# Optimization experiments

Measured on AMD Instinct MI355X. Metric: run time of the kernel, lower is better.

Reference implementation:

```python
import jax, jax.numpy as jnp
from jax import lax

D_MODEL = 1024
BATCH = 4
SEQ = 4096
DEPTH = 2

GRID_W = 64
CTX_LEN = 256
EPS = 1e-6
ROPE_BASE = 10000.0

CONV_CH = 256
CONV_K = 31
RET_HEADS = 4
RET_DK = 64
RET_DV = 64
RET_CHUNK = 64
MLA_HEADS = 8
MLA_Q_RANK = 256
MLA_KV_RANK = 128
MLA_NOPE = 64
MLA_ROPE = 32
MLA_V = 64
D_MIX = CONV_CH + RET_HEADS * RET_DV + MLA_HEADS * MLA_V
PROJ_SIZES = (2 * CONV_CH, RET_HEADS * RET_DK, RET_HEADS * RET_DK, RET_HEADS * RET_DV, RET_HEADS * RET_DV,
              MLA_Q_RANK, MLA_KV_RANK, MLA_ROPE)
D_IN = 2 * CONV_CH + 2 * RET_HEADS * RET_DK + 2 * RET_HEADS * RET_DV + MLA_Q_RANK + MLA_KV_RANK + MLA_ROPE
D_FF = ((8 * D_MODEL // 3 + 255) // 256) * 256
ATTN_BLOCK = 128


def rmsnorm(x, g):
    xf = x.astype(jnp.float32)
    y = xf * lax.rsqrt(jnp.mean(xf * xf, axis=-1, keepdims=True) + EPS)
    return (y * g.astype(jnp.float32)).astype(x.dtype)


def layernorm(x, g, b):
    xf = x.astype(jnp.float32)
    mu = jnp.mean(xf, axis=-1, keepdims=True)
    var = jnp.mean(jnp.square(xf - mu), axis=-1, keepdims=True)
    y = (xf - mu) * lax.rsqrt(var + EPS)
    return (y * g.astype(jnp.float32) + b.astype(jnp.float32)).astype(x.dtype)


def modulate(h, shift, scale):
    return h * (1.0 + scale[:, None, :]) + shift[:, None, :]


def _rotate_half_axis(x, pos):
    f = x.shape[-1] // 2
    inv = ROPE_BASE ** (-jnp.arange(f, dtype=jnp.float32) / f)
    ang = pos.astype(jnp.float32)[:, None] * inv[None, :]
    cos = jnp.cos(ang)[None, :, None, :]
    sin = jnp.sin(ang)[None, :, None, :]
    xf = x.astype(jnp.float32)
    x1, x2 = xf[..., :f], xf[..., f:]
    return jnp.concatenate([x1 * cos - x2 * sin, x1 * sin + x2 * cos], axis=-1).astype(x.dtype)


def rope_2d(x, row, col):
    h = x.shape[-1] // 2
    return jnp.concatenate([_rotate_half_axis(x[..., :h], row), _rotate_half_axis(x[..., h:], col)], axis=-1)


def split_proj(p):
    B, T, _ = p.shape
    parts = []
    off = 0
    for s in PROJ_SIZES:
        parts.append(p[..., off:off + s])
        off += s
    a, q, k, v, g, cq, ckv, kr = parts
    q = q.reshape(B, T, RET_HEADS, RET_DK)
    k = k.reshape(B, T, RET_HEADS, RET_DK) * (RET_DK ** -0.5)
    v = v.reshape(B, T, RET_HEADS, RET_DV)
    return a, q, k, v, g, cq, ckv, kr


def conv_module(a, w_dw, b_dw, ln_g, ln_b):
    u, gt = jnp.split(a, 2, axis=-1)
    y = u * jax.nn.sigmoid(gt)
    y = lax.conv_general_dilated(y, w_dw[:, None, :], window_strides=(1,),
                                 padding=[(CONV_K // 2, CONV_K // 2)],
                                 dimension_numbers=('NWC', 'WIO', 'NWC'),
                                 feature_group_count=CONV_CH) + b_dw
    return jax.nn.silu(layernorm(y, ln_g, ln_b))


def retention_dir(q, k, v, log_g, s0, strict):
    B, T, H, DK = q.shape
    DV = v.shape[-1]
    C = RET_CHUNK
    N = T // C

    def chunks(t):
        return t.astype(jnp.float32).reshape(B, N, C, H, t.shape[-1]).transpose(1, 0, 3, 2, 4)

    qc, kc, vc = chunks(q), chunks(k), chunks(v)
    lg = log_g.astype(jnp.float32)[:, None]
    idx = jnp.arange(C, dtype=jnp.float32)
    diff = idx[:, None] - idx[None, :]
    mask = (diff > 0) if strict else (diff >= 0)
    dmat = jnp.where(mask[None], jnp.exp(lg[:, :, None] * jnp.maximum(diff, 0.0)[None]), 0.0)
    xi = jnp.exp(lg * (idx + 1.0))[:, :, None]
    zeta = jnp.exp(lg * (C - 1.0 - idx))[:, :, None]
    g_chunk = jnp.exp(lg * C)[:, :, None]

    def step(s, inp):
        qi, ki, vi = inp
        inner = jnp.einsum('bhcd,bhmd->bhcm', qi, ki) * dmat
        o = jnp.einsum('bhcm,bhmv->bhcv', inner, vi) + jnp.einsum('bhcd,bhdv->bhcv', qi, s) * xi
        s = s * g_chunk + jnp.einsum('bhmd,bhmv->bhdv', ki * zeta, vi)
        return s, o

    s, o = lax.scan(step, s0, (qc, kc, vc))
    o = o.transpose(1, 0, 3, 2, 4).reshape(B, T, H, DV)
    return o, s


def retention_bidir(q, k, v, log_g, s_fwd, s_bwd):
    o_f, sf = retention_dir(q, k, v, log_g[0], s_fwd, False)
    o_b, sb = retention_dir(q[:, ::-1], k[:, ::-1], v[:, ::-1], log_g[1], s_bwd, True)
    return o_f + o_b[:, ::-1], sf, sb


def retention_final_states(k, v, log_g):
    T = k.shape[1]
    pos = jnp.arange(T, dtype=jnp.float32)
    lg = log_g.astype(jnp.float32)
    wf = jnp.exp(lg[0][None, :] * (T - 1.0 - pos)[:, None])
    wb = jnp.exp(lg[1][None, :] * pos[:, None])
    kf = k.astype(jnp.float32)
    vf = v.astype(jnp.float32)
    sf = jnp.einsum('bthd,th,bthv->bhdv', kf, wf, vf)
    sb = jnp.einsum('bthd,th,bthv->bhdv', kf, wb, vf)
    return sf, sb


def head_groupnorm(o, g):
    B, T, H, DV = o.shape
    mu = jnp.mean(o, axis=-1, keepdims=True)
    var = jnp.mean(jnp.square(o - mu), axis=-1, keepdims=True)
    y = ((o - mu) * lax.rsqrt(var + EPS)).reshape(B, T, H * DV)
    return y * g.astype(jnp.float32)


def mla_q(cq, q_norm_g, w_uq, row, col):
    B, T, _ = cq.shape
    q = (rmsnorm(cq, q_norm_g) @ w_uq).reshape(B, T, MLA_HEADS, MLA_NOPE + MLA_ROPE)
    q_nope, q_rope = q[..., :MLA_NOPE], q[..., MLA_NOPE:]
    if row is not None:
        q_rope = rope_2d(q_rope, row, col)
    return jnp.concatenate([q_nope, q_rope], axis=-1)


def mla_kv(ckv, kr, kv_norm_g, w_ukv, row, col):
    B, T, _ = ckv.shape
    kv = (rmsnorm(ckv, kv_norm_g) @ w_ukv).reshape(B, T, MLA_HEADS, MLA_NOPE + MLA_V)
    k_nope, v = kv[..., :MLA_NOPE], kv[..., MLA_NOPE:]
    kr = kr[:, :, None, :]
    if row is not None:
        kr = rope_2d(kr, row, col)
    k = jnp.concatenate([k_nope, jnp.broadcast_to(kr, (B, T, MLA_HEADS, MLA_ROPE))], axis=-1)
    return k, v


def block_attention(q, k, v):
    B, T, H, dq = q.shape
    dv = v.shape[-1]
    nb = T // ATTN_BLOCK
    scale = dq ** -0.5
    qb = q.reshape(B, nb, ATTN_BLOCK, H, dq).transpose(1, 0, 2, 3, 4)

    def one(qi):
        s = jnp.einsum('bqhd,bkhd->bhqk', qi, k).astype(jnp.float32) * scale
        p = jax.nn.softmax(s, axis=-1).astype(v.dtype)
        return jnp.einsum('bhqk,bkhd->bqhd', p, v)

    o = lax.map(one, qb)
    return o.transpose(1, 0, 2, 3, 4).reshape(B, T, H * dv)


def mixer_out(a, o_ret, g, att, conv_w, conv_b, conv_ln_g, conv_ln_b, ret_gn_g, w_out):
    y_conv = conv_module(a, conv_w, conv_b, conv_ln_g, conv_ln_b)
    y_ret = head_groupnorm(o_ret, ret_gn_g).astype(g.dtype) * jax.nn.silu(g)
    return jnp.concatenate([y_conv, y_ret, att], axis=-1) @ w_out


def swiglu(h, w1, w2):
    u, gt = jnp.split(h @ w1, 2, axis=-1)
    return (jax.nn.silu(gt) * u) @ w2


def setup_inputs(seed: int = 0) -> dict:
    key = jax.random.key(seed)
    ks = iter(jax.random.split(key, 32))
    L = DEPTH

    def nrm(shape, scale):
        return jax.random.normal(next(ks), shape, jnp.float32) * scale

    def gain(n):
        return 1.0 + nrm((L, n), 0.02)

    base = jnp.log1p(-jnp.power(2.0, -5.0 - jnp.arange(RET_HEADS, dtype=jnp.float32)))
    return {
        "x": nrm((BATCH, SEQ, D_MODEL), 1.0),
        "c": nrm((BATCH, D_MODEL), 1.0),
        "ctx": nrm((BATCH, CTX_LEN, D_MODEL), 1.0),
        "c_ctx": nrm((D_MODEL,), 1.0),
        "mod_w": nrm((L, D_MODEL, 6 * D_MODEL), 0.5 * D_MODEL ** -0.5),
        "mod_b": nrm((L, 6 * D_MODEL), 0.02),
        "pre1_g": gain(D_MODEL),
        "post1_g": gain(D_MODEL),
        "pre2_g": gain(D_MODEL),
        "post2_g": gain(D_MODEL),
        "w_in": nrm((L, D_MODEL, D_IN), D_MODEL ** -0.5),
        "conv_w": nrm((L, CONV_K, CONV_CH), CONV_K ** -0.5),
        "conv_b": nrm((L, CONV_CH), 0.02),
        "conv_ln_g": gain(CONV_CH),
        "conv_ln_b": nrm((L, CONV_CH), 0.02),
        "ret_log_decay": base[None, None, :] * jnp.exp(nrm((L, 2, RET_HEADS), 0.1)),
        "ret_gn_g": gain(RET_HEADS * RET_DV),
        "mla_q_norm_g": gain(MLA_Q_RANK),
        "mla_w_uq": nrm((L, MLA_Q_RANK, MLA_HEADS * (MLA_NOPE + MLA_ROPE)), MLA_Q_RANK ** -0.5),
        "mla_kv_norm_g": gain(MLA_KV_RANK),
        "mla_w_ukv": nrm((L, MLA_KV_RANK, MLA_HEADS * (MLA_NOPE + MLA_V)), MLA_KV_RANK ** -0.5),
        "w_out": nrm((L, D_MIX, D_MODEL), D_MIX ** -0.5),
        "ffn_w_in": nrm((L, D_MODEL, 2 * D_FF), D_MODEL ** -0.5),
        "ffn_w_out": nrm((L, D_FF, D_MODEL), D_FF ** -0.5),
    }


def reference(x, c, ctx, c_ctx, mod_w, mod_b, pre1_g, post1_g, pre2_g, post2_g, w_in, conv_w, conv_b,
              conv_ln_g, conv_ln_b, ret_log_decay, ret_gn_g, mla_q_norm_g, mla_w_uq, mla_kv_norm_g, mla_w_ukv,
              w_out, ffn_w_in, ffn_w_out):
    B, T, _ = x.shape
    ROWS = T // GRID_W
    row = jnp.repeat(jnp.arange(ROWS, dtype=jnp.int32), GRID_W)
    col = jnp.tile(jnp.arange(GRID_W, dtype=jnp.int32), ROWS)
    xc = ctx
    for l in range(DEPTH):
        last = l == DEPTH - 1
        sh1, sc1, g1, sh2, sc2, g2 = jnp.split(jax.nn.silu(c) @ mod_w[l] + mod_b[l], 6, axis=-1)
        csh1, csc1, cg1, csh2, csc2, cg2 = jnp.split(jax.nn.silu(c_ctx)[None] @ mod_w[l] + mod_b[l], 6, axis=-1)

        pl = modulate(rmsnorm(x, pre1_g[l]), sh1, sc1) @ w_in[l]
        pc = modulate(rmsnorm(xc, pre1_g[l]), csh1, csc1) @ w_in[l]
        aL, qL, kL, vL, gL, cqL, ckvL, krL = split_proj(pl)
        aC, qC, kC, vC, gC, cqC, ckvC, krC = split_proj(pc)

        lgd = ret_log_decay[l]
        if last:
            sf, sb = retention_final_states(kC, vC, lgd)
        else:
            zeros = jnp.zeros((B, RET_HEADS, RET_DK, RET_DV), jnp.float32)
            oC_ret, sf, sb = retention_bidir(qC, kC, vC, lgd, zeros, zeros)
        oL_ret, _, _ = retention_bidir(rope_2d(qL, row, col), rope_2d(kL, row, col), vL, lgd, sf, sb)

        kmC, vmC = mla_kv(ckvC, krC, mla_kv_norm_g[l], mla_w_ukv[l], None, None)
        kmL, vmL = mla_kv(ckvL, krL, mla_kv_norm_g[l], mla_w_ukv[l], row, col)
        qmL = mla_q(cqL, mla_q_norm_g[l], mla_w_uq[l], row, col)
        attL = block_attention(qmL, jnp.concatenate([kmC, kmL], axis=1), jnp.concatenate([vmC, vmL], axis=1))

        yL = mixer_out(aL, oL_ret, gL, attL, conv_w[l], conv_b[l], conv_ln_g[l], conv_ln_b[l], ret_gn_g[l], w_out[l])
        x = x + g1[:, None, :] * rmsnorm(yL, post1_g[l])
        if not last:
            qmC = mla_q(cqC, mla_q_norm_g[l], mla_w_uq[l], None, None)
            attC = block_attention(qmC, kmC, vmC)
            yC = mixer_out(aC, oC_ret, gC, attC, conv_w[l], conv_b[l], conv_ln_g[l], conv_ln_b[l], ret_gn_g[l], w_out[l])
            xc = xc + cg1[:, None, :] * rmsnorm(yC, post1_g[l])

        hL = swiglu(modulate(rmsnorm(x, pre2_g[l]), sh2, sc2), ffn_w_in[l], ffn_w_out[l])
        x = x + g2[:, None, :] * rmsnorm(hL, post2_g[l])
        if not last:
            hC = swiglu(modulate(rmsnorm(xc, pre2_g[l]), csh2, csc2), ffn_w_in[l], ffn_w_out[l])
            xc = xc + cg2[:, None, :] * rmsnorm(hC, post2_g[l])
    return x
```

## Files before the change

kernel.hip:

```cpp
#include <hip/hip_runtime.h>
#include <hip/hip_cooperative_groups.h>
#include <stdint.h>
#include <cstdio>
namespace cg = cooperative_groups;

typedef unsigned short bf16_t;
typedef __attribute__((ext_vector_type(8))) short bf16x8;
typedef __attribute__((ext_vector_type(16))) float f32x16;
typedef __attribute__((ext_vector_type(4))) unsigned u32x4;

#define DEV __device__ __forceinline__
#define MFMA(a, b, c) __builtin_amdgcn_mfma_f32_32x32x16_bf16((a), (b), (c), 0, 0, 0)

constexpr int DM = 1024;
constexpr int NB = 4;
constexpr int SEQ = 4096;
constexpr int CTXL = 256;
constexpr int NL = NB * SEQ;
constexpr int NC = NB * CTXL;
constexpr int MR = NL + NC;
constexpr int DIN = 1952;
constexpr int PST = 2048;
constexpr int DFF = 2816;
constexpr int SKV = CTXL + SEQ;
// ... 394 lines not shown
    a = bflo(u.w); ss += a * a; a = bfhi(u.w); ss += a * a;
  }
  ss += __shfl_xor(ss, 1);
  float* sf = (float*)smem;
  if (half == 0) sf[row] = rsqrtf(ss / (float)K + EPSF);
  __syncthreads();
  rs0 = sf[wm * 64 + r];
  rs1 = sf[wm * 64 + 32 + r];
  __syncthreads();
}

DEV void mla_q_tile(const Params& p, int mt, int nt, unsigned char* smem) {
  const int lane = otid() & 63, w = otid() >> 6;
  const int wm = w & 1, wn = w >> 1, r = lane & 31, hh = lane >> 5;
  const bf16_t* P = (const bf16_t*)(p.ws + OFF_P);
  const int m0 = mt * 128, n0 = nt * 128;
  const float* RSP = (const float*)(p.ws + OFF_RSP);
  float4 ra[2], rb[2];
#pragma unroll
  for (int mi = 0; mi < 2; mi++) {
    const float* rp = RSP + (size_t)(m0 + wm * 64 + mi * 32 + r) * 12;
    ra[mi] = *(const float4*)(rp);
    rb[mi] = *(const float4*)(rp + 4);
  }
  f32x16 acc[2][2];
  gemm_main(P + 1536, PST, (const bf16_t*)(p.ws + WT_UQ), 256, 4, m0, n0, smem, acc);
  float rs[2];
#pragma unroll
  for (int mi = 0; mi < 2; mi++)
    rs[mi] = rsqrtf((ra[mi].x + ra[mi].y + ra[mi].z + ra[mi].w + rb[mi].x + rb[mi].y + rb[mi].z + rb[mi].w) * (1.f / 256.f) + EPSF);
  const float2* tab8 = (const float2*)(p.ws + OFF_TAB8);
  bf16_t* QM = (bf16_t*)(p.ws + OFF_QM);
  bf16_t* QC = (bf16_t*)(p.ws + OFF_QC);
  const float qscale = 0.10206207261596575f * 1.4426950408889634f;
#pragma unroll
  for (int ni = 0; ni < 2; ni++)
#pragma unroll
    for (int mi = 0; mi < 2; mi++) {
      const int hq = nt, off = wn * 64 + ni * 32;
      if (off >= 96) continue;
      const int m = m0 + wm * 64 + mi * 32 + r;
      const bool lat = m < NL;
      const int t = m & 4095;
      f32x16 v = acc[ni][mi];
      const float sc = rs[mi] * qscale;
#pragma unroll
      for (int i = 0; i < 16; i++) v[i] *= sc;
      if (off == 64 && lat) {
#pragma unroll
        for (int g = 0; g < 2; g++) {
          const int pos = g ? (t & 63) : (t >> 6);
#pragma unroll
          for (int e = 0; e < 4; e++) {
            const int rg = 8 * g + e;
            const float2 cs = tab8[pos * 8 + e + 4 * hh];
            const float x1 = v[rg], x2 = v[rg + 4];
            v[rg] = x1 * cs.x - x2 * cs.y;
            v[rg + 4] = x1 * cs.y + x2 * cs.x;
          }
        }
      }
      bf16_t* dst;
      if (lat) {
        const int b = m >> 12;
        dst = QM + ((size_t)(b * 8 + hq) * SEQ + t) * 96 + off + 4 * hh;
      } else {
        const int mc = m - NL;
        const int b = mc >> 8, s = mc & 255;
        dst = QC + ((size_t)(b * 8 + hq) * CTXL + s) * 96 + off + 4 * hh;
      }
#pragma unroll
      for (int q = 0; q < 4; q++) store4(dst + 8 * q, v[4 * q], v[4 * q + 1], v[4 * q + 2], v[4 * q + 3]);
    }
}

DEV void mla_kv_tile(const Params& p, int mt, int nt, unsigned char* smem) {
  const int tid = otid(), lane = tid & 63, w = tid >> 6;
  const int wm = w & 1, wn = w >> 1, r = lane & 31, hh = lane >> 5;
  const bf16_t* P = (const bf16_t*)(p.ws + OFF_P);
  bf16_t* KM = (bf16_t*)(p.ws + OFF_KM);
  bf16_t* VT = (bf16_t*)(p.ws + OFF_VT);
  const int m0 = mt * 128, n0 = nt * 128;
  const int hk = nt;
  {
    const int row = tid >> 1, half = tid & 1;
    const int m = m0 + row;
    int b, spos;
    if (m < NL) { b = m >> 12; spos = CTXL + (m & 4095); } else { const int mc = m - NL; b = mc >> 8; spos = mc & 255; }
    const uint4* src = (const uint4*)(P + (size_t)m * PST + 1920 + half * 16);
    uint4* dst = (uint4*)(KM + ((size_t)(b * 8 + hk) * SKV + spos) * 96 + 64 + half * 16);
    const uint4 a = src[0], c = src[1];
    dst[0] = a;
    dst[1] = c;
  }
  const float* RSP = (const float*)(p.ws + OFF_RSP);
  float4 rc[2];
#pragma unroll
  for (int mi = 0; mi < 2; mi++) rc[mi] = *(const float4*)(RSP + (size_t)(m0 + wm * 64 + mi * 32 + r) * 12 + 8);
  f32x16 acc[2][2];
  gemm_main(P + 1792, PST, (const bf16_t*)(p.ws + WT_UKV), 128, 2, m0, n0, smem, acc);
  float rs[2];
#pragma unroll
  for (int mi = 0; mi < 2; mi++) rs[mi] = rsqrtf((rc[mi].x + rc[mi].y + rc[mi].z + rc[mi].w) * (1.f / 128.f) + EPSF);
#pragma unroll
  for (int ni = 0; ni < 2; ni++)
#pragma unroll
    for (int mi = 0; mi < 2; mi++) {
      const int m = m0 + wm * 64 + mi * 32 + r;
      int b, spos;
      if (m < NL) { b = m >> 12; spos = CTXL + (m & 4095); } else { const int mc = m - NL; b = mc >> 8; spos = mc & 255; }
      f32x16 v = acc[ni][mi];
#pragma unroll
      for (int i = 0; i < 16; i++) v[i] *= rs[mi];
      if (wn == 0) {
        bf16_t* dst = KM + ((size_t)(b * 8 + hk) * SKV + spos) * 96 + ni * 32 + 4 * hh;
#pragma unroll
        for (int q = 0; q < 4; q++) store4(dst + 8 * q, v[4 * q], v[4 * q + 1], v[4 * q + 2], v[4 * q + 3]);
      } else {
        bf16_t* dst = VT + ((size_t)(b * 8 + hk) * 64 + ni * 32) * SKV + spos;
#pragma unroll
        for (int rg = 0; rg < 16; rg += 2) {
          const unsigned u = cvtpk(v[rg], v[rg + 1]);
          const size_t o0 = (size_t)nloc(rg, hh) * SKV;
          dst[o0] = (bf16_t)(u & 0xffff);
          dst[o0 + SKV] = (bf16_t)(u >> 16);
        }
      }
    }
}

template <int QT>
DEV void attn_task(const Params& p, int b, int hq, int q0, bool isctx, int nkeys, unsigned char* smem) {
  const int tid = otid(), lane = tid & 63, w = tid >> 6;
  const int r = lane & 31, hh = lane >> 5;
  const bf16_t* Qb = isctx ? (const bf16_t*)(p.ws + OFF_QC) + (size_t)(b * 8 + hq) * CTXL * 96
                           : (const bf16_t*)(p.ws + OFF_QM) + (size_t)(b * 8 + hq) * SEQ * 96;
  const bf16_t* Kb = (const bf16_t*)(p.ws + OFF_KM) + (size_t)(b * 8 + hq) * SKV * 96;
  const bf16_t* Vb = (const bf16_t*)(p.ws + OFF_VT) + (size_t)(b * 8 + hq) * 64 * SKV;
  bf16_t* CAT = (bf16_t*)(p.ws + OFF_CAT);
  const int qw0 = q0 + w * (32 * QT);
  bf16x8 qf[QT][6];
#pragma unroll
  for (int qt = 0; qt < QT; qt++)
#pragma unroll
    for (int s = 0; s < 6; s++) qf[qt][s] = *(const bf16x8*)(Qb + (size_t)(qw0 + qt * 32 + r) * 96 + 16 * s + 8 * hh);
  f32x16 O[2][QT];
  float mrow[QT], lrow[QT];
#pragma unroll
  for (int qt = 0; qt < QT; qt++) {
    zero16(O[0][qt]);
    zero16(O[1][qt]);
    mrow[qt] = -1e30f;
    lrow[qt] = 0.f;
  }
  const int vdv0 = tid >> 3, vc = tid & 7;
  const int kap = (r & 0x13) | ((r & 4) << 1) | ((r & 8) >> 1);
  const int ntiles = nkeys >> 6;
  uint4 rk0, rk1, rk2, rv0, rv1;
  const bf16_t* vg0 = Vb + (size_t)vdv0 * SKV + vc * 8;
  const bf16_t* vg1 = Vb + (size_t)(vdv0 + 32) * SKV + vc * 8;
  {
    const uint4* kg = (const uint4*)(Kb);
    rk0 = kg[tid];
    rk1 = kg[tid + 256];
    rk2 = kg[tid + 512];
    rv0 = *(const uint4*)(vg0);
    rv1 = *(const uint4*)(vg1);
  }
  int kwo0, kwo1, kwo2;
  {
    int ci = tid, key = ci / 12, c = ci - key * 12;
    kwo0 = key * 208 + c * 16;
    ci = tid + 256; key = ci / 12; c = ci - key * 12;
    kwo1 = key * 208 + c * 16;
    ci = tid + 512; key = ci / 12; c = ci - key * 12;
    kwo2 = key * 208 + c * 16;
  }
  const int vwo = vdv0 * 128 + ((vc ^ ((vdv0 >> 1) & 7)) << 4);
  *(uint4*)(smem + kwo0) = rk0;
  *(uint4*)(smem + kwo1) = rk1;
  *(uint4*)(smem + kwo2) = rk2;
  *(uint4*)(smem + 13312 + vwo) = rv0;
  *(uint4*)(smem + 13312 + vwo + 4096) = rv1;
// ... 52 lines not shown
          O[1][qt][i] *= alpha;
        }
      }
      const float mcur = mrow[qt];
      float sum = 0.f;
#pragma unroll
      for (int mt = 0; mt < 2; mt++)
#pragma unroll
        for (int i = 0; i < 16; i++) {
          const float pv = __builtin_amdgcn_exp2f(S[mt][qt][i] - mcur);
          S[mt][qt][i] = pv;
          sum += pv;
        }
      lrow[qt] += sum;
#pragma unroll
      for (int ks = 0; ks < 4; ks++) {
        const int mt = ks >> 1, o = 8 * (ks & 1);
        u32x4 u;
        u.x = cvtpk(S[mt][qt][o + 0], S[mt][qt][o + 1]);
        u.y = cvtpk(S[mt][qt][o + 2], S[mt][qt][o + 3]);
        u.z = cvtpk(S[mt][qt][o + 4], S[mt][qt][o + 5]);
        u.w = cvtpk(S[mt][qt][o + 6], S[mt][qt][o + 7]);
        pf[qt][ks] = __builtin_bit_cast(bf16x8, u);
      }
    }
#pragma unroll
    for (int ks = 0; ks < 4; ks++) {
      const int ch = ((2 * ks + hh) ^ rsw) << 4;
      const bf16x8 v0 = *(const bf16x8*)(Vl + r * 128 + ch);
      const bf16x8 v1 = *(const bf16x8*)(Vl + (32 + r) * 128 + ch);
#pragma unroll
      for (int qt = 0; qt < QT; qt++) {
        O[0][qt] = MFMA(v0, pf[qt][ks], O[0][qt]);
        O[1][qt] = MFMA(v1, pf[qt][ks], O[1][qt]);
      }
    }
    if (kt + 1 < ntiles) {
      unsigned char* nb = smem + (cur ^ 1) * 21504;
      *(uint4*)(nb + kwo0) = rk0;
      *(uint4*)(nb + kwo1) = rk1;
      *(uint4*)(nb + kwo2) = rk2;
      *(uint4*)(nb + 13312 + vwo) = rv0;
      *(uint4*)(nb + 13312 + vwo + 4096) = rv1;
    }
    __syncthreads();
  }
#pragma unroll
  for (int qt = 0; qt < QT; qt++) {
    const float lt = lrow[qt] + __shfl_xor(lrow[qt], 32);
    const float inv = 1.f / lt;
    const int qi = qw0 + qt * 32 + r;
    const int m = isctx ? (NL + b * CTXL + qi) : (b * SEQ + qi);
#pragma unroll
    for (int dvt = 0; dvt < 2; dvt++) {
      bf16_t* dst = CAT + (size_t)m * DM + 512 + hq * 64 + dvt * 32 + 4 * hh;
#pragma unroll
      for (int q = 0; q < 4; q++)
        store4(dst + 8 * q, O[dvt][qt][4 * q] * inv, O[dvt][qt][4 * q + 1] * inv, O[dvt][qt][4 * q + 2] * inv,
               O[dvt][qt][4 * q + 3] * inv);
    }
  }
}

DEV int chunk_rowbase(int b, int cidx) { return cidx < 4 ? NL + b * CTXL + cidx * 64 : b * SEQ + (cidx - 4) * 64; }

DEV void ret_local_task(const Params& p, int b, int cidx, int h) {
  const int lane = otid() & 63, w = otid() >> 6;
  const int r = lane & 31, hh = lane >> 5;
  const int dvh = w & 1, dkh = w >> 1;
  const int rowbase = chunk_rowbase(b, cidx);
  const bf16_t* VRT = (const bf16_t*)(p.ws + OFF_VRT);
  const bf16_t* KTF = (const bf16_t*)(p.ws + OFF_KTF);
  const bf16_t* KTB = (const bf16_t*)(p.ws + OFF_KTB);
  float* UB = (float*)(p.ws + OFF_UBUF);
  const bf16_t* arow = VRT + (size_t)(h * 64 + dvh * 32 + r) * MR + rowbase + 8 * hh;
  const size_t boff = (size_t)(h * 64 + dkh * 32 + r) * MR + rowbase + 8 * hh;
  bf16x8 va[4], kf[4], kb[4];
#pragma unroll
  for (int s = 0; s < 4; s++) {
    va[s] = *(const bf16x8*)(arow + 16 * s);
    kf[s] = *(const bf16x8*)(KTF + boff + 16 * s);
    kb[s] = *(const bf16x8*)(KTB + boff + 16 * s);
  }
  f32x16 uf, ub;
  zero16(uf);
  zero16(ub);
#pragma unroll
  for (int s = 0; s < 4; s++) {
    uf = MFMA(va[s], kf[s], uf);
    ub = MFMA(va[s], kb[s], ub);
  }
#pragma unroll
  for (int dir = 0; dir < 2; dir++) {
    float* Up = UB + ((((size_t)dir * 4 + b) * 4 + h) * 68 + cidx) * 4096 + (dvh * 32) * 64 + dkh * 32 + r;
#pragma unroll
    for (int rg = 0; rg < 16; rg++) Up[nloc(rg, hh) * 64] = dir == 0 ? uf[rg] : ub[rg];
  }
}

DEV void ret_scan_elem(const Params& p, int l) {
  const int gid = blockIdx.x * 256 + otid();
  const float* __restrict__ UB = (const float*)(p.ws + OFF_UBUF);
  bf16_t* __restrict__ ST = (bf16_t*)(p.ws + OFF_ST);
  for (int idx = gid; idx < 32 * 4096; idx += gridDim.x * 256) {
    const int e = idx & 4095, dbh = idx >> 12;
    const int dir = dbh >> 4, h = dbh & 3;
    const float g64 = __expf(p.ret_log_decay[l * 8 + dir * 4 + h] * 64.f);
    const float* Up = UB + (size_t)dbh * 68 * 4096 + e;
    bf16_t* Sp = ST + (size_t)dbh * 68 * 4096 + e;
    float u[68];
#pragma unroll
    for (int c = 0; c < 68; c++) u[c] = Up[(size_t)c * 4096];
    float sv[68];
    float S = 0.f;
    if (dir == 0) {
#pragma unroll
      for (int c = 0; c < 68; c++) {
        sv[c] = S;
        S = S * g64 + u[c];
      }
    } else {
#pragma unroll
      for (int c = 3; c >= 0; c--) {
        sv[c] = S;
        S = S * g64 + u[c];
      }
#pragma unroll
      for (int c = 67; c >= 4; c--) {
        sv[c] = S;
        S = S * g64 + u[c];
      }
    }
#pragma unroll
    for (int c = 0; c < 68; c++) Sp[(size_t)c * 4096] = (bf16_t)(cvtpk(sv[c], sv[c]) & 0xffff);
  }
}

DEV void ret_out_task(const Params& p, int l, int b, int cidx, int hp) {
  const int lane = otid() & 63, w = otid() >> 6;
  const int r = lane & 31, hh = lane >> 5;
  const int h = hp * 2 + (w >> 1), jh = w & 1;
  const int rowbase = chunk_rowbase(b, cidx);
  const bf16_t* P = (const bf16_t*)(p.ws + OFF_P);
  const bf16_t* VRT = (const bf16_t*)(p.ws + OFF_VRT);
  const bf16_t* ST = (const bf16_t*)(p.ws + OFF_ST);
  bf16_t* CAT = (bf16_t*)(p.ws + OFF_CAT);
  const int kap = (r & 0x13) | ((r & 4) << 1) | ((r & 8) >> 1);
  const int j = jh * 32 + r;
  const size_t mrow = (size_t)(rowbase + j);
  bf16x8 qf[4];
#pragma unroll
  for (int s = 0; s < 4; s++) qf[s] = *(const bf16x8*)(P + mrow * PST + 512 + h * 64 + 16 * s + 8 * hh);
  bf16x8 kfr[2][4];
#pragma unroll
  for (int mt = 0; mt < 2; mt++)
#pragma unroll
    for (int s = 0; s < 4; s++)
      kfr[mt][s] = *(const bf16x8*)(P + (size_t)(rowbase + mt * 32 + kap) * PST + 768 + h * 64 + 16 * s + 8 * hh);
  bf16x8 vfr[4][2];
#pragma unroll
  for (int ks = 0; ks < 4; ks++)
#pragma unroll
    for (int dvt = 0; dvt < 2; dvt++)
      vfr[ks][dvt] = *(const bf16x8*)(VRT + (size_t)(h * 64 + dvt * 32 + r) * MR + rowbase + 16 * ks + 8 * hh);
  __builtin_amdgcn_sched_barrier(0);
  f32x16 X[2];
// ... 248 lines not shown
#pragma unroll
      for (int u = 0; u < 2; u++)
#pragma unroll
        for (int i = 0; i < 4; i++)
          ss[u] += xv[u][i].x * xv[u][i].x + xv[u][i].y * xv[u][i].y + xv[u][i].z * xv[u][i].z + xv[u][i].w * xv[u][i].w;
      ss[0] = wave_sum(ss[0]);
      ss[1] = wave_sum(ss[1]);
#pragma unroll
      for (int u = 0; u < 2; u++) {
        const float rs = rsqrtf(ss[u] * (1.f / 1024.f) + EPSF);
#pragma unroll
        for (int i = 0; i < 4; i++) {
          const int col = lane * 4 + 256 * i;
          const float4 g = prg[i];
          const float4 sh = shv[i];
          const float4 sc = scv[i];
          store4(Abuf + (size_t)(m + u) * DM + col, xv[u][i].x * rs * g.x * (1.f + sc.x) + sh.x,
                 xv[u][i].y * rs * g.y * (1.f + sc.y) + sh.y, xv[u][i].z * rs * g.z * (1.f + sc.z) + sh.z,
                 xv[u][i].w * rs * g.w * (1.f + sc.w) + sh.w);
        }
      }
    }
  }
}

DEV void wconv_task(const float* src, int K, int N, bf16_t* dst, int tile, int mode, const float* kscale, unsigned char* smem) {
  const int tid = otid();
  const int nkt = K >> 6;
  const int kt = tile % nkt, ntile = tile / nkt;
  const int k0 = kt * 64, n0 = ntile * 64;
  float* ts = (float*)smem;
  const int nn = tid & 63, kk0 = tid >> 6;
  const int nd = n0 + nn;
  int sc = nd;
  if (mode == 2) {
    const int g = nd >> 6, wi = nd & 63;
    sc = wi < 32 ? g * 32 + wi : DFF + g * 32 + (wi - 32);
  }
  if (mode == 3) {
    const int hq = nd >> 7, wi = nd & 127;
    sc = wi < 96 ? hq * 96 + wi : N;
  }
  const bool valid = sc < N;
  const int scc = valid ? sc : 0;
  float lv[16];
#pragma unroll
  for (int i = 0; i < 16; i++) lv[i] = src[(size_t)(k0 + kk0 + 4 * i) * N + scc];
#pragma unroll
  for (int i = 0; i < 16; i++) {
    const int kk = kk0 + 4 * i;
    float v = valid ? lv[i] : 0.f;
    if (kscale) v *= kscale[k0 + kk];
    ts[kk * 65 + nn] = v;
  }
  __syncthreads();
  const int np = tid >> 2, kq = tid & 3;
  float vals[16];
#pragma unroll
  for (int e = 0; e < 16; e++) vals[e] = ts[(kq * 16 + e) * 65 + np];
  uint4 o0, o1;
  o0.x = cvtpk(vals[0], vals[1]); o0.y = cvtpk(vals[2], vals[3]); o0.z = cvtpk(vals[4], vals[5]); o0.w = cvtpk(vals[6], vals[7]);
  o1.x = cvtpk(vals[8], vals[9]); o1.y = cvtpk(vals[10], vals[11]); o1.z = cvtpk(vals[12], vals[13]); o1.w = cvtpk(vals[14], vals[15]);
  uint4* dp = (uint4*)(dst + (size_t)(n0 + np) * K + k0 + kq * 16);
  dp[0] = o0;
  dp[1] = o1;
  __syncthreads();
}

constexpr int WC_WIN = 16 * 32, WC_WOUT = 16 * 16, WC_FIN = 16 * 88, WC_FOUT = 44 * 16, WC_UQ = 4 * 16, WC_UKV = 2 * 16;
constexpr int WC_TOTAL = WC_WIN + WC_WOUT + WC_FIN + WC_FOUT + WC_UQ + WC_UKV;

DEV void wconv_dispatch(const Params& p, int l, int t, unsigned char* smem) {
  if (t < WC_WIN) { wconv_task(p.w_in + (size_t)l * 1024 * DIN, 1024, DIN, (bf16_t*)(p.ws + WT_WIN), t, 0, nullptr, smem); return; }
  t -= WC_WIN;
  if (t < WC_WOUT) { wconv_task(p.w_out + (size_t)l * 1024 * 1024, 1024, 1024, (bf16_t*)(p.ws + WT_WOUT), t, 0, nullptr, smem); return; }
  t -= WC_WOUT;
  if (t < WC_FIN) { wconv_task(p.ffn_w_in + (size_t)l * 1024 * 5632, 1024, 5632, (bf16_t*)(p.ws + WT_FIN), t, 2, nullptr, smem); return; }
  t -= WC_FIN;
  if (t < WC_FOUT) { wconv_task(p.ffn_w_out + (size_t)l * DFF * 1024, DFF, 1024, (bf16_t*)(p.ws + WT_FOUT), t, 0, nullptr, smem); return; }
  t -= WC_FOUT;
  if (t < WC_UQ) { wconv_task(p.mla_w_uq + (size_t)l * 256 * 768, 256, 768, (bf16_t*)(p.ws + WT_UQ), t, 3, p.mla_q_norm_g + l * 256, smem); return; }
  t -= WC_UQ;
  wconv_task(p.mla_w_ukv + (size_t)l * 128 * 1024, 128, 1024, (bf16_t*)(p.ws + WT_UKV), t, 0, p.mla_kv_norm_g + l * 128, smem);
}

DEV void mod_task(const Params& p, int task, unsigned char* smem) {
  const int tid = otid();
  const int l = task / 96, cgp = task % 96, col0 = cgp * 64;
  float* sv = (float*)smem;
#pragma unroll
  for (int j = 0; j < 16; j++) {
    const int i = tid + 256 * j;
    sv[i] = siluf(p.c[i]);
  }
#pragma unroll
  for (int j = 0; j < 4; j++) {
    const int i = tid + 256 * j;
    sv[4096 + i] = siluf(p.c_ctx[i]);
  }
  __syncthreads();
  const int col = tid & 63, kg = tid >> 6;
  float a0 = 0.f, a1 = 0.f, a2 = 0.f, a3 = 0.f, a4 = 0.f;
  const float* wp = p.mod_w + ((size_t)l * 1024 + kg * 256) * 6144 + col0 + col;
  for (int kb = 0; kb < 256; kb += 32) {
    float wv[32];
#pragma unroll
    for (int i = 0; i < 32; i++) wv[i] = wp[(size_t)(kb + i) * 6144];
    __builtin_amdgcn_sched_barrier(0);
#pragma unroll
    for (int i = 0; i < 32; i++) {
      const int kk = kg * 256 + kb + i;
      a0 += sv[kk] * wv[i];
      a1 += sv[1024 + kk] * wv[i];
      a2 += sv[2048 + kk] * wv[i];
      a3 += sv[3072 + kk] * wv[i];
      a4 += sv[4096 + kk] * wv[i];
    }
  }
  float* red = sv + 5120;
  red[(kg * 5 + 0) * 64 + col] = a0;
  red[(kg * 5 + 1) * 64 + col] = a1;
  red[(kg * 5 + 2) * 64 + col] = a2;
  red[(kg * 5 + 3) * 64 + col] = a3;
  red[(kg * 5 + 4) * 64 + col] = a4;
  __syncthreads();
  float* modv = (float*)(p.ws + OFF_MODV);
  for (int i = tid; i < 320; i += 256) {
    const int mb = i >> 6, cc = i & 63;
    float s = 0.f;
#pragma unroll
    for (int g = 0; g < 4; g++) s += red[(g * 5 + mb) * 64 + cc];
    modv[(size_t)(l * 5 + mb) * 6144 + col0 + cc] = s + p.mod_b[l * 6144 + col0 + cc];
  }
  __syncthreads();
}

DEV void tab_task(const Params& p) {
  float2* tab16 = (float2*)(p.ws + OFF_TAB16);
  float2* tab8 = (float2*)(p.ws + OFF_TAB8);
  for (int i = otid(); i < 1024 + 512; i += 256) {
    if (i < 1024) {
      const int pos = i >> 4, f = i & 15;
      const float inv = __builtin_amdgcn_exp2f(-(float)f * (13.287712379549449f / 16.f));
      const float ang = (float)pos * inv;
      tab16[i] = make_float2(__cosf(ang), __sinf(ang));
    } else {
      const int ii = i - 1024;
      const int pos = ii >> 3, f = ii & 7;
      const float inv = __builtin_amdgcn_exp2f(-(float)f * (13.287712379549449f / 8.f));
      const float ang = (float)pos * inv;
      tab8[ii] = make_float2(__cosf(ang), __sinf(ang));
    }
  }
}


#define XB_TMO      128
#define XB_XCNT(j)  (256  + 64 * (j))
#define XB_XSUB(j)  (1280 + 64 * (j))
#define XB_XGEN(j)  (2304 + 64 * (j))
#define XB_TOP      3328
#define XB_TOPGEN   3392
#define XCD_BAR_WORDS 3456
#define XB_SPIN_CAP (1u << 20)
DEV unsigned xb_ld(unsigned* p) { return __hip_atomic_load(p, __ATOMIC_RELAXED, __HIP_MEMORY_SCOPE_AGENT); }
DEV unsigned xb_add(unsigned* p, unsigned v) { return __hip_atomic_fetch_add(p, v, __ATOMIC_RELAXED, __HIP_MEMORY_SCOPE_AGENT); }
DEV unsigned xb_xcc_id() { return (unsigned)__builtin_amdgcn_s_getreg((3 << 11) | 20) & 0xFu; }
#define XB_SPIN(cond, bar) do { unsigned _sp = 0; while (cond) { __builtin_amdgcn_s_sleep(1); \
    if ((++_sp & 255u) == 0u) { if (xb_ld(&(bar)[XB_TMO])) break; if (_sp > XB_SPIN_CAP) { atomicAdd(&(bar)[XB_TMO], 1u); break; } } } } while (0)
struct XcdBarrier { unsigned* bar; unsigned x; unsigned nloc, nx; };
DEV void xcd_barrier_complete(unsigned* bar, unsigned x, unsigned& nloc, unsigned& nx) {
  const unsigned G = gridDim.x * gridDim.y * gridDim.z;
  unsigned sum, cnt, mine, sp = 0u;
  for (;;) {
    sum = 0u; cnt = 0u; mine = 0u;
#pragma unroll
    for (unsigned j = 0; j < 16; ++j) { const unsigned c = xb_ld(&bar[XB_XCNT(j)]); sum += c; cnt += (c > 0u) ? 1u : 0u; mine = (j == x) ? c : mine; }
    if (sum == G) break;
    __builtin_amdgcn_s_sleep(1);
    if ((++sp & 255u) == 0u) { if (xb_ld(&bar[XB_TMO])) break; if (sp > XB_SPIN_CAP) { atomicAdd(&bar[XB_TMO], 1u); break; } }
  }
  nloc = mine > 0u ? mine : 1u; nx = cnt > 0u ? cnt : 1u;
}
DEV void xcd_barrier(XcdBarrier& b) {
  asm volatile("s_waitcnt vmcnt(0)" ::: "memory");
  __syncthreads();
  if (otid() == 0) {
    unsigned* bar = b.bar;
    __builtin_amdgcn_s_waitcnt(0);
    if (b.nloc == 0u) xcd_barrier_complete(bar, b.x, b.nloc, b.nx);
    const unsigned nloc = b.nloc, nx = b.nx;
    const unsigned old = xb_add(&bar[XB_XSUB(b.x)], 1u);
    const unsigned gen = old / nloc;
    if (old + 1u == (gen + 1u) * nloc) {
      __builtin_amdgcn_fence(__ATOMIC_RELEASE, "agent");
      asm volatile("s_waitcnt vmcnt(0)" ::: "memory");
      const unsigned og = xb_add(&bar[XB_TOP], 1u);
      const unsigned tg = og / nx;
      if (og + 1u == (tg + 1u) * nx) xb_add(&bar[XB_TOPGEN], 1u);
      else XB_SPIN(xb_ld(&bar[XB_TOPGEN]) == tg, bar);
      __builtin_amdgcn_fence(__ATOMIC_ACQUIRE, "agent");
      xb_add(&bar[XB_XGEN(b.x)], 1u);
      asm volatile("s_waitcnt vmcnt(0)" ::: "memory");
    } else {
      XB_SPIN(xb_ld(&bar[XB_XGEN(b.x)]) == gen, bar);
      __builtin_amdgcn_fence(__ATOMIC_ACQUIRE, "agent");
      asm volatile("s_waitcnt vmcnt(0)" ::: "memory");
    }
  }
  b.nloc = __builtin_amdgcn_readfirstlane(b.nloc);
  b.nx = __builtin_amdgcn_readfirstlane(b.nx);
  __syncthreads();
}

constexpr int ATT_QT = 1;
constexpr int ATT_QB = 128 * ATT_QT;

DEV void run_phase(const Params& pin, int ph, unsigned char* smem) {
  Params p = pin;
  {
    size_t zoff;
    asm volatile("s_mov_b64 %0, 0" : "=s"(zoff));
    p.ws = pin.ws + zoff;
  }
  const int bid = blockIdx.x, nb = gridDim.x;
  float* modv = (float*)(p.ws + OFF_MODV);
  float* XC = (float*)(p.ws + OFF_XC);
  bf16_t* ABUF = (bf16_t*)(p.ws + OFF_ABUF);
  bf16_t* YB = (bf16_t*)(p.ws + OFF_Y);
  if (ph == 0) {
    const int total = WC_TOTAL + 192 + 1;
    for (int t = bid; t < total; t += nb) {
      if (t < 192) mod_task(p, t, smem);
      else if (t == 192) tab_task(p);
      else wconv_dispatch(p, 0, t - 193, smem);
    }
    return;
  }
  if (ph == 1) {
    row_phase(p, MR, p.x, p.ctx, nullptr, nullptr, nullptr, 0, nullptr, nullptr, p.pre1_g, modv, 0, 1, ABUF);
    return;
  }
  const int l = (ph - 2) / 10;
  int k = (ph - 2) % 10;
  if (k == 2) { ret_scan_elem(p, l); return; }
  if (k > 2) k -= 1;
  const bool last = (l == 1);
  const int MT_ALL = MR / 128, MT_ACT = last ? NL / 128 : MR / 128;
  switch (k) {
    case 0: {
      const int total = MT_ALL * 16;
      for (int t = bid; t < total; t += nb) {
        const int mt = t % MT_ALL, nt = t / MT_ALL;
        f32x16 acc[2][2];
        gemm_main(ABUF, DM, (const bf16_t*)(p.ws + WT_WIN), DM, 16, mt * 128, nt * 128, smem, acc);
        epi_win(p, l, acc, mt * 128, nt * 128, smem);
      }
    } break;
    case 1: {
      const int nconv = (last ? NL : MR) / 32;
      const int nloc_t = 4 * 68 * 4;
      const int total = nloc_t + nconv;
      for (int t = bid; t < total; t += nb) {
        if (t < nloc_t) ret_local_task(p, (t >> 2) & 3, t >> 4, t & 3);
        else conv_task(p, l, t - nloc_t, smem);
      }
    } break;
    case 2: {
      const int nq = MT_ACT * 8, nkv = MT_ALL * 8;
      const int nret = (last ? 64 : 68) * 4 * 2;
      const int total = nq + nkv + nret;
      for (int t = bid; t < total; t += nb) {
        if (t < nq) mla_q_tile(p, t % MT_ACT, t / MT_ACT, smem);
        else if (t < nq + nkv) { const int u = t - nq; mla_kv_tile(p, u % MT_ALL, u / MT_ALL, smem); }
        else {
          const int u = t - nq - nkv;
          const int hp = u & 1, bb = (u >> 1) & 3, cc = u >> 3;
          ret_out_task(p, l, bb, last ? cc + 4 : cc, hp);
        }
      }
    } break;
    case 3: {
      const int nlat = 32 * (SEQ / ATT_QB);
      const int nctx = last ? 0 : 32 * (CTXL / ATT_QB);
      const int total = nlat + nctx;
      for (int t = bid; t < total; t += nb) {
        if (t < nlat) {
          const int bh = t % 32, qb = t / 32;
          attn_task<ATT_QT>(p, bh >> 3, bh & 7, qb * ATT_QB, false, SKV, smem);
        } else {
          const int u = t - nlat;
          const int bh = u % 32, qb = u / 32;
          attn_task<ATT_QT>(p, bh >> 3, bh & 7, qb * ATT_QB, true, CTXL, smem);
        }
      }
    } break;
    case 4: {
      const int total = MT_ACT * 8;
      for (int t = bid; t < total; t += nb) {
        const int mt = t % MT_ACT, nt = t / MT_ACT;
        f32x16 acc[2][2];
        gemm_main((const bf16_t*)(p.ws + OFF_CAT), DM, (const bf16_t*)(p.ws + WT_WOUT), DM, 16, mt * 128, nt * 128, smem, acc);
        epi_plain(acc, YB, DM, mt * 128, nt * 128, smem);
      }
    } break;
    case 5: {
      const float* ml = modv + (size_t)l * 5 * 6144;
      row_phase(p, last ? NL : MR, l == 0 ? p.x : p.out, l == 0 ? p.ctx : XC, YB, p.post1_g + l * DM, ml, 2, p.out, XC,
                p.pre2_g + l * DM, ml, 3, 4, ABUF);
    } break;
    case 6: {
      const int total = MT_ACT * 44;
      for (int t = bid; t < total; t += nb) {
        const int mt = t % MT_ACT, nt = t / MT_ACT;
        f32x16 acc[2][2];
        gemm_main(ABUF, DM, (const bf16_t*)(p.ws + WT_FIN), DM, 16, mt * 128, nt * 128, smem, acc);
        epi_swiglu(acc, (bf16_t*)(p.ws + OFF_ACT), mt * 128, nt * 128, smem);
      }
    } break;
    case 7: {
      const int total = MT_ACT * 8;
      for (int t = bid; t < total; t += nb) {
        const int mt = t % MT_ACT, nt = t / MT_ACT;
        f32x16 acc[2][2];
        gemm_main((const bf16_t*)(p.ws + OFF_ACT), DFF, (const bf16_t*)(p.ws + WT_FOUT), DFF, 44, mt * 128, nt * 128, smem, acc);
        epi_plain(acc, YB, DM, mt * 128, nt * 128, smem);
      }
    } break;
    case 8: {
      const float* ml = modv + (size_t)l * 5 * 6144;
      if (!last) {
        for (int t = bid; t < WC_TOTAL; t += nb) wconv_dispatch(p, 1, t, smem);
        const float* mn = modv + (size_t)(l + 1) * 5 * 6144;
        row_phase(p, MR, p.out, XC, YB, p.post2_g + l * DM, ml, 5, p.out, XC, p.pre1_g + (l + 1) * DM, mn, 0, 1, ABUF);
      } else {
        row_phase(p, NL, p.out, XC, YB, p.post2_g + l * DM, ml, 5, p.out, XC, nullptr, nullptr, 0, 0, nullptr);
      }
    } break;
  }
}

__global__ void __launch_bounds__(256, 2) mega_kernel(Params p) {
  __shared__ __attribute__((aligned(16))) unsigned char smem[65536];
  XcdBarrier xb;
  xb.bar = (unsigned*)(p.ws + OFF_BAR);
  xb.x = xb_xcc_id();
  xb.nloc = 0u;
  xb.nx = 0u;
  if (threadIdx.x == 0) (void)xb_add(&xb.bar[XB_XCNT(xb.x)], 1u);
  for (int ph = p.ph_lo; ph < p.ph_hi; ph++) {
    run_phase(p, ph, smem);
    if (ph + 1 < p.ph_hi) xcd_barrier(xb);
#ifdef PROBE_DUP_RAW
    if (ph >= 2 && (ph - 2) % 10 == PROBE_DUP_RAW) { run_phase(p, ph, smem); xcd_barrier(xb); }
#endif
  }
}

extern "C" void kernel_launch(void* const* d_in, const int* in_sizes, int n_in, void* d_out, int out_size, void* d_ws,
                              size_t ws_size, hipStream_t stream) {
  static int grid_blocks = 0;
  if (!grid_blocks) {
    int dev = 0, cus = 0, per_cu = 0;
    hipGetDevice(&dev);
    hipDeviceGetAttribute(&cus, hipDeviceAttributeMultiprocessorCount, dev);
    hipOccupancyMaxActiveBlocksPerMultiprocessor(&per_cu, mega_kernel, 256, 0);
    if (per_cu > 2) per_cu = 2;
    if (per_cu < 1) per_cu = 1;
    grid_blocks = cus * per_cu;
  }
  Params p{};
  const float** pp = (const float**)&p;
  for (int i = 0; i < 24; i++) pp[i] = (const float*)d_in[i];
  p.out = (float*)d_out;
  p.ws = (unsigned char*)d_ws;
#ifndef SPLIT_LAUNCH
#define SPLIT_LAUNCH 0
#endif
#if SPLIT_LAUNCH
  for (int ph = 0; ph < 22; ph++) {
    p.ph_lo = ph;
    p.ph_hi = ph + 1;
    void* args[] = {&p};
    hipError_t e = hipLaunchCooperativeKernel((void*)mega_kernel, dim3(grid_blocks), dim3(256), args, 0, stream);
    if (e != hipSuccess) fprintf(stderr, "cooperative launch failed: %s (grid %d)\n", hipGetErrorString(e), grid_blocks);
  }
#else
  p.ph_lo = 0;
  p.ph_hi = 22;
  hipMemsetAsync((unsigned char*)d_ws + OFF_BAR, 0, XCD_BAR_WORDS * 4, stream);
  void* args[] = {&p};
  hipError_t e = hipLaunchCooperativeKernel((void*)mega_kernel, dim3(grid_blocks), dim3(256), args, 0, stream);
  if (e != hipSuccess) fprintf(stderr, "cooperative launch failed: %s (grid %d)\n", hipGetErrorString(e), grid_blocks);
#endif
}

__global__ void __launch_bounds__(256, 2) regalloc_anchor_kernel(Params p) {
  __shared__ __attribute__((aligned(16))) unsigned char smem[65536];
  attn_task<ATT_QT>(p, blockIdx.x, blockIdx.y, 0, false, SKV, smem);
}
```

Before: 2.026 ms.

## Spread weight conversions into idle tail slots of GEMM phases

```diff
diff --git a/kernel.hip b/kernel.hip
--- a/kernel.hip
+++ b/kernel.hip
@@ -500,6 +500,8 @@
   bf16_t* VT = (bf16_t*)(p.ws + OFF_VT);
   const int m0 = mt * 128, n0 = nt * 128;
   const int hk = nt;
+  uint4 kr_a, kr_c;
+  uint4* kr_dst;
   {
     const int row = tid >> 1, half = tid & 1;
     const int m = m0 + row;
@@ -507,9 +509,9 @@
     if (m < NL) { b = m >> 12; spos = CTXL + (m & 4095); } else { const int mc = m - NL; b = mc >> 8; spos = mc & 255; }
     const uint4* src = (const uint4*)(P + (size_t)m * PST + 1920 + half * 16);
     uint4* dst = (uint4*)(KM + ((size_t)(b * 8 + hk) * SKV + spos) * 96 + 64 + half * 16);
-    const uint4 a = src[0], c = src[1];
-    dst[0] = a;
-    dst[1] = c;
+    kr_a = src[0];
+    kr_c = src[1];
+    kr_dst = dst;
   }
   const float* RSP = (const float*)(p.ws + OFF_RSP);
   float4 rc[2];
@@ -517,6 +519,8 @@
   for (int mi = 0; mi < 2; mi++) rc[mi] = *(const float4*)(RSP + (size_t)(m0 + wm * 64 + mi * 32 + r) * 12 + 8);
   f32x16 acc[2][2];
   gemm_main(P + 1792, PST, (const bf16_t*)(p.ws + WT_UKV), 128, 2, m0, n0, smem, acc);
+  kr_dst[0] = kr_a;
+  kr_dst[1] = kr_c;
   float rs[2];
 #pragma unroll
   for (int mi = 0; mi < 2; mi++) rs[mi] = rsqrtf((rc[mi].x + rc[mi].y + rc[mi].z + rc[mi].w) * (1.f / 128.f) + EPSF);
@@ -735,6 +739,7 @@
     kf[s] = *(const bf16x8*)(KTF + boff + 16 * s);
     kb[s] = *(const bf16x8*)(KTB + boff + 16 * s);
   }
+  __builtin_amdgcn_sched_barrier(0);
   f32x16 uf, ub;
   zero16(uf);
   zero16(ub);
@@ -1149,6 +1154,58 @@
   if (t < WC_UQ) { wconv_task(p.mla_w_uq + (size_t)l * 256 * 768, 256, 768, (bf16_t*)(p.ws + WT_UQ), t, 3, p.mla_q_norm_g + l * 256, smem); return; }
   t -= WC_UQ;
   wconv_task(p.mla_w_ukv + (size_t)l * 128 * 1024, 128, 1024, (bf16_t*)(p.ws + WT_UKV), t, 0, p.mla_kv_norm_g + l * 128, smem);
+}
+
+DEV void wconv_one(const Params& p, int which, int l, int t, unsigned char* smem) {
+  switch (which) {
+    case 0: wconv_task(p.w_in + (size_t)l * 1024 * DIN, 1024, DIN, (bf16_t*)(p.ws + WT_WIN), t, 0, nullptr, smem); break;
+    case 1: wconv_task(p.w_out + (size_t)l * 1024 * 1024, 1024, 1024, (bf16_t*)(p.ws + WT_WOUT), t, 0, nullptr, smem); break;
+    case 2: wconv_task(p.ffn_w_in + (size_t)l * 1024 * 5632, 1024, 5632, (bf16_t*)(p.ws + WT_FIN), t, 2, nullptr, smem); break;
+    case 3: wconv_task(p.ffn_w_out + (size_t)l * DFF * 1024, DFF, 1024, (bf16_t*)(p.ws + WT_FOUT), t, 0, nullptr, smem); break;
+    case 4: wconv_task(p.mla_w_uq + (size_t)l * 256 * 768, 256, 768, (bf16_t*)(p.ws + WT_UQ), t, 3, p.mla_q_norm_g + l * 256, smem); break;
+    default: wconv_task(p.mla_w_ukv + (size_t)l * 128 * 1024, 128, 1024, (bf16_t*)(p.ws + WT_UKV), t, 0, p.mla_kv_norm_g + l * 128, smem); break;
+  }
+}
+constexpr int WSET_N0 = WC_WIN;
+constexpr int WSET_N1 = WC_WOUT + WC_UQ + WC_UKV;
+constexpr int WSET_N2 = WC_FIN + WC_FOUT;
+constexpr int WSET_N3 = WC_WIN + WC_UQ + WC_UKV + WC_WOUT + WC_FIN;
+constexpr int WSET_N4 = WC_FOUT;
+DEV void wconv_set(const Params& p, int set, int t, unsigned char* smem) {
+  if (set == 0) { wconv_one(p, 0, 0, t, smem); return; }
+  if (set == 1) {
+    if (t < WC_WOUT) { wconv_one(p, 1, 0, t, smem); return; }
+    t -= WC_WOUT;
+    if (t < WC_UQ) { wconv_one(p, 4, 0, t, smem); return; }
+    wconv_one(p, 5, 0, t - WC_UQ, smem);
+    return;
+  }
+  if (set == 2) {
+    if (t < WC_FIN) { wconv_one(p, 2, 0, t, smem); return; }
+    wconv_one(p, 3, 0, t - WC_FIN, smem);
+    return;
+  }
+  if (set == 3) {
+    if (t < WC_WIN) { wconv_one(p, 0, 1, t, smem); return; }
+    t -= WC_WIN;
+    if (t < WC_UQ) { wconv_one(p, 4, 1, t, smem); return; }
+    t -= WC_UQ;
+    if (t < WC_UKV) { wconv_one(p, 5, 1, t, smem); return; }
+    t -= WC_UKV;
+    if (t < WC_WOUT) { wconv_one(p, 1, 1, t, smem); return; }
+    wconv_one(p, 2, 1, t - WC_WOUT, smem);
+    return;
+  }
+  wconv_one(p, 3, 1, t, smem);
+}
+
+DEV void wconv_tail(const Params& p, int set, int nconv, int ntile, unsigned char* smem) {
+  const int nb = gridDim.x, bid = blockIdx.x;
+  const int rem = ntile % nb;
+  if (rem == 0) { for (int j = bid; j < nconv; j += nb) wconv_set(p, set, j, smem); return; }
+  if (bid < rem) return;
+  const int nidle = nb - rem;
+  for (int j = bid - rem; j < nconv; j += nidle) wconv_set(p, set, j, smem);
 }
 
 DEV void mod_task(const Params& p, int task, unsigned char* smem) {
@@ -1296,11 +1353,11 @@
   bf16_t* ABUF = (bf16_t*)(p.ws + OFF_ABUF);
   bf16_t* YB = (bf16_t*)(p.ws + OFF_Y);
   if (ph == 0) {
-    const int total = WC_TOTAL + 192 + 1;
+    const int total = WSET_N0 + 192 + 1;
     for (int t = bid; t < total; t += nb) {
       if (t < 192) mod_task(p, t, smem);
       else if (t == 192) tab_task(p);
-      else wconv_dispatch(p, 0, t - 193, smem);
+      else wconv_set(p, 0, t - 193, smem);
     }
     return;
   }
@@ -1323,6 +1380,7 @@
         gemm_main(ABUF, DM, (const bf16_t*)(p.ws + WT_WIN), DM, 16, mt * 128, nt * 128, smem, acc);
         epi_win(p, l, acc, mt * 128, nt * 128, smem);
       }
+      wconv_tail(p, last ? 4 : 1, last ? WSET_N4 : WSET_N1, total, smem);
     } break;
     case 1: {
       const int nconv = (last ? NL : MR) / 32;
@@ -1370,6 +1428,7 @@
         gemm_main((const bf16_t*)(p.ws + OFF_CAT), DM, (const bf16_t*)(p.ws + WT_WOUT), DM, 16, mt * 128, nt * 128, smem, acc);
         epi_plain(acc, YB, DM, mt * 128, nt * 128, smem);
       }
+      if (!last) wconv_tail(p, 2, WSET_N2, total, smem);
     } break;
     case 5: {
       const float* ml = modv + (size_t)l * 5 * 6144;
@@ -1393,11 +1452,11 @@
         gemm_main((const bf16_t*)(p.ws + OFF_ACT), DFF, (const bf16_t*)(p.ws + WT_FOUT), DFF, 44, mt * 128, nt * 128, smem, acc);
         epi_plain(acc, YB, DM, mt * 128, nt * 128, smem);
       }
+      if (!last) wconv_tail(p, 3, WSET_N3, total, smem);
     } break;
     case 8: {
       const float* ml = modv + (size_t)l * 5 * 6144;
       if (!last) {
-        for (int t = bid; t < WC_TOTAL; t += nb) wconv_dispatch(p, 1, t, smem);
         const float* mn = modv + (size_t)(l + 1) * 5 * 6144;
         row_phase(p, MR, p.out, XC, YB, p.post2_g + l * DM, ml, 5, p.out, XC, p.pre1_g + (l + 1) * DM, mn, 0, 1, ABUF);
       } else {
```

Measured after the change: 2.017 ms. Within noise of the previous version (-0.4%).
